# Optimization experiments

Measured on AMD Instinct MI355X. Metric: run time of the kernel, lower is better.

The kernel has to match this reference:

```python
import math
import jax, jax.numpy as jnp
from jax import lax
import numpy as np

D_MODEL = 1024
BATCH = 2
SEQ = 8192
DEPTH = 2

HEAD_DIM = 64
MIX_WIDTH = D_MODEL
N_MIXERS = 4
HEADS_PER_MIXER = MIX_WIDTH // (N_MIXERS * HEAD_DIM)
GROUP_WIDTH = HEADS_PER_MIXER * HEAD_DIM
N_HEADS_TOTAL = N_MIXERS * HEADS_PER_MIXER
QUERY_BLOCK = 128
NUM_BUCKETS = 32
REL_MAX_DIST = 2048
DILATED_CONFIGS = ((128, 1), (512, 4), (2048, 16))
SWA_WINDOW = 128
SWA_KV_HEADS = HEADS_PER_MIXER // 2
DIFF_QK_DIM = HEAD_DIM // 2
CMP_LEN = 32
CMP_STRIDE = 16
CMP_HIDDEN = 256
SLC_BLOCK = 64
SLC_TOPK = 16
NSA_WINDOW = 512
NSA_BRANCHES = 3
RMS_EPS = 1e-6
NEG_INF = -1e30
FORCE_SELECT = 1e9
TINY = 1e-30
PROJ_SIZES = (
    GROUP_WIDTH, GROUP_WIDTH, GROUP_WIDTH,
    GROUP_WIDTH, SWA_KV_HEADS * HEAD_DIM, SWA_KV_HEADS * HEAD_DIM,
    GROUP_WIDTH, GROUP_WIDTH, GROUP_WIDTH,
    GROUP_WIDTH, HEAD_DIM, HEAD_DIM, HEAD_DIM, HEAD_DIM, HEAD_DIM, HEAD_DIM,
    HEADS_PER_MIXER * NSA_BRANCHES,
    MIX_WIDTH,
)
PROJ_WIDTH = sum(PROJ_SIZES)


def rms_norm(t, g):
    tf = t.astype(jnp.float32)
    y = tf * lax.rsqrt(jnp.mean(tf * tf, axis=-1, keepdims=True) + RMS_EPS) * g.astype(jnp.float32)
    return y.astype(t.dtype)


def t5_bucket(dist):
    n = jnp.maximum(dist, 0)
    max_exact = NUM_BUCKETS // 2
    nf = jnp.maximum(n, 1).astype(jnp.float32)
    large = max_exact + (jnp.log(nf / max_exact) / math.log(REL_MAX_DIST / max_exact)
                         * (NUM_BUCKETS - max_exact)).astype(jnp.int32)
    large = jnp.minimum(large, NUM_BUCKETS - 1)
    return jnp.where(n < max_exact, n, large)


def rel_bias(dist, table_h):
    return jnp.take(table_h, t5_bucket(dist), axis=0).astype(jnp.float32)


def masked_probs(s, valid, sink=None):
    s = jnp.where(valid, s, NEG_INF)
    m = jnp.max(s, axis=-1, keepdims=True)
    if sink is not None:
        m = jnp.maximum(m, sink)
    p = jnp.exp(s - m) * valid
    den = jnp.sum(p, axis=-1, keepdims=True)
    if sink is not None:
        den = den + jnp.exp(sink - m)
    return p, m, den


def banded_attention(q, k, v, table_h, max_dist, dist_scale=1, sink=None):
    bt, nh, seq_len, dh = q.shape
    n_prev = -(-max_dist // QUERY_BLOCK)
    nb = -(-seq_len // QUERY_BLOCK)
    pad = nb * QUERY_BLOCK - seq_len
    pad_seq = lambda t: jnp.pad(t, ((0, 0), (0, 0), (0, pad), (0, 0))).reshape(bt, nh, nb, QUERY_BLOCK, dh)
    qb = pad_seq(q)
    front = ((0, 0), (0, 0), (n_prev, 0), (0, 0), (0, 0))
    kbp = jnp.pad(pad_seq(k), front)
    vbp = jnp.pad(pad_seq(v), front)
    kk = jnp.concatenate([kbp[:, :, i:i + nb] for i in range(n_prev + 1)], axis=3)
    vv = jnp.concatenate([vbp[:, :, i:i + nb] for i in range(n_prev + 1)], axis=3)
    s = jnp.einsum('bhnqd,bhnkd->bhnqk', qb, kk).astype(jnp.float32) * (dh ** -0.5)
    qi = jnp.arange(QUERY_BLOCK)
    kj = jnp.arange((n_prev + 1) * QUERY_BLOCK) - n_prev * QUERY_BLOCK
    dist = qi[:, None] - kj[None, :]
    kpos = jnp.arange(nb)[:, None] * QUERY_BLOCK + kj[None, :]
    valid = ((dist >= 0) & (dist <= max_dist))[None] & (kpos >= 0)[:, None, :]
    s = s + rel_bias(dist * dist_scale, table_h).transpose(2, 0, 1)[:, None]
    if sink is not None:
        sink = sink.astype(jnp.float32).reshape(-1, 1, 1, 1)
    p, m, den = masked_probs(s, valid, sink)
    o = jnp.einsum('bhnqk,bhnkd->bhnqd', p, vv.astype(jnp.float32)) / den
    lse = (m + jnp.log(den))[..., 0]
    o = o.reshape(bt, nh, nb * QUERY_BLOCK, dh)[:, :, :seq_len]
    lse = lse.reshape(bt, nh, nb * QUERY_BLOCK)[:, :, :seq_len]
    return o.astype(q.dtype), lse


def dilated_attention(q, k, v, table_h):
    b, nh, s, dh = q.shape
    outs, lses = [], []
    for window, rate in DILATED_CONFIGS:
        fold = lambda t: t.reshape(b, nh, s // rate, rate, dh).transpose(0, 3, 1, 2, 4).reshape(b * rate, nh, s // rate, dh)
        o, lse = banded_attention(fold(q), fold(k), fold(v), table_h, window // rate, dist_scale=rate)
        outs.append(o.reshape(b, rate, nh, s // rate, dh).transpose(0, 2, 3, 1, 4).reshape(b, nh, s, dh).astype(jnp.float32))
        lses.append(lse.reshape(b, rate, nh, s // rate).transpose(0, 2, 3, 1).reshape(b, nh, s))
    wts = jax.nn.softmax(jnp.stack(lses, axis=0), axis=0)
    return jnp.sum(wts[..., None] * jnp.stack(outs, axis=0), axis=0).astype(q.dtype)


def diff_attention(q, k, v, lam, table_h):
    b, nh, s, _, dq = q.shape
    dv = v.shape[-1]
    kpos = jnp.arange(s)
    vf = v.astype(jnp.float32)
    lam = lam.astype(jnp.float32)

    def block(n):
        qb = lax.dynamic_slice_in_dim(q, n * QUERY_BLOCK, QUERY_BLOCK, axis=2)
        sc = jnp.einsum('bhqcd,bhkcd->bhcqk', qb, k).astype(jnp.float32) * (dq ** -0.5)
        qpos = n * QUERY_BLOCK + jnp.arange(QUERY_BLOCK)
        dist = qpos[:, None] - kpos[None, :]
        sc = sc + rel_bias(dist, table_h).transpose(2, 0, 1)[:, None]
        p, _, den = masked_probs(sc, dist >= 0)
        p = p / den
        a = p[:, :, 0] - lam * p[:, :, 1]
        return jnp.einsum('bhqk,bhkd->bhqd', a, vf)

    o = lax.map(block, jnp.arange(s // QUERY_BLOCK))
    return o.transpose(1, 2, 0, 3, 4).reshape(b, nh, s, dv)


def compress(t, pos, w1, b1, w2, b2):
    b, s, dh = t.shape
    chunks = t.reshape(b, s // CMP_STRIDE, CMP_STRIDE, dh)
    blocks = jnp.concatenate([chunks[:, :-1], chunks[:, 1:]], axis=2) + pos
    blocks = blocks.reshape(b, blocks.shape[1], CMP_LEN * dh)
    return jax.nn.gelu(blocks @ w1 + b1) @ w2 + b2


def nsa_attention(q, k_c, v_c, k_s, v_s, k_w, v_w, gates, cmp_pos, cmp_w1, cmp_b1, cmp_w2, cmp_b2, k_gains, table_h):
    b, nh, s, dh = q.shape
    scale = dh ** -0.5
    kc = rms_norm(compress(k_c, cmp_pos[0], cmp_w1[0], cmp_b1[0], cmp_w2[0], cmp_b2[0]), k_gains[0])
    vc = compress(v_c, cmp_pos[1], cmp_w1[1], cmp_b1[1], cmp_w2[1], cmp_b2[1]).astype(jnp.float32)
    n_cmp = kc.shape[1]
    cmp_end = jnp.arange(n_cmp) * CMP_STRIDE + CMP_LEN - 1
    n_blk = s // SLC_BLOCK
    n_sel = min(SLC_TOPK, n_blk)
    blk_ids = jnp.arange(n_blk)
    overlap = ((cmp_end[:, None] - CMP_LEN + 1 < (blk_ids[None, :] + 1) * SLC_BLOCK)
               & (cmp_end[:, None] >= blk_ids[None, :] * SLC_BLOCK)).astype(jnp.float32)
    ks_blocks = rms_norm(k_s, k_gains[1]).reshape(b, n_blk, SLC_BLOCK, dh)
    vs_blocks = v_s.reshape(b, n_blk, SLC_BLOCK, dh)
    b_idx = jnp.arange(b)[:, None, None]

    def chunk(n):
        qb = lax.dynamic_slice_in_dim(q, n * QUERY_BLOCK, QUERY_BLOCK, axis=2)
        qpos = n * QUERY_BLOCK + jnp.arange(QUERY_BLOCK)
        cdist = qpos[:, None] - cmp_end[None, :]
        sc = jnp.einsum('bhqd,bcd->bhqc', qb, kc).astype(jnp.float32) * scale
        sc = sc + rel_bias(cdist, table_h).transpose(2, 0, 1)
        p, _, den = masked_probs(sc, cdist >= 0)
        p = p / jnp.maximum(den, TINY)
        o_cmp = jnp.einsum('bhqc,bcd->bhqd', p, vc)
        imp = jnp.einsum('bhqc,cj->bqj', p, overlap)
        cur = qpos // SLC_BLOCK
        forced = (blk_ids == 0) | (blk_ids == cur[:, None]) | (blk_ids == cur[:, None] - 1)
        imp = jnp.where(forced, FORCE_SELECT, jnp.where(blk_ids <= cur[:, None], imp, NEG_INF))
        _, idx = lax.top_k(imp, n_sel)
        ks = ks_blocks[b_idx, idx].reshape(b, QUERY_BLOCK, n_sel * SLC_BLOCK, dh)
        vs = vs_blocks[b_idx, idx].reshape(b, QUERY_BLOCK, n_sel * SLC_BLOCK, dh)
        kpos = (idx[..., None] * SLC_BLOCK + jnp.arange(SLC_BLOCK)).reshape(b, QUERY_BLOCK, n_sel * SLC_BLOCK)
        sdist = qpos[None, :, None] - kpos
        ss = jnp.einsum('bhqd,bqkd->bhqk', qb, ks).astype(jnp.float32) * scale
        ss = ss + jnp.moveaxis(rel_bias(sdist, table_h), -1, 1)
        p2, _, den2 = masked_probs(ss, (sdist >= 0)[:, None])
        o_slc = jnp.einsum('bhqk,bqkd->bhqd', p2, vs.astype(jnp.float32)) / den2
        return o_cmp, o_slc

    o_cmp, o_slc = lax.map(chunk, jnp.arange(s // QUERY_BLOCK))
    unblock = lambda o: o.transpose(1, 2, 0, 3, 4).reshape(b, nh, s, dh)
    kw = jnp.repeat(rms_norm(k_w, k_gains[2])[:, None], nh, axis=1)
    vw = jnp.repeat(v_w[:, None], nh, axis=1)
    o_win, _ = banded_attention(q, kw, vw, table_h, NSA_WINDOW - 1)
    g = jax.nn.sigmoid(gates.astype(jnp.float32))
    o = g[..., 0:1] * unblock(o_cmp) + g[..., 1:2] * unblock(o_slc) + g[..., 2:3] * o_win.astype(jnp.float32)
    return o.astype(q.dtype)


def setup_inputs(seed: int = 0) -> dict:
    key = jax.random.key(seed)
    ks = jax.random.split(key, 15)
    nrm = lambda k, shape, sc: sc * jax.random.normal(k, shape, jnp.float32)
    return {
        'x': nrm(ks[0], (BATCH, SEQ, D_MODEL), 1.0),
        'rel_bias_table': nrm(ks[1], (NUM_BUCKETS, N_HEADS_TOTAL), 0.5),
        'norm_w': 1.0 + nrm(ks[2], (DEPTH, D_MODEL), 0.02),
        'w_in': nrm(ks[3], (DEPTH, D_MODEL, PROJ_WIDTH), D_MODEL ** -0.5),
        'w_out': nrm(ks[4], (DEPTH, MIX_WIDTH, D_MODEL), MIX_WIDTH ** -0.5),
        'qk_gain': 1.0 + nrm(ks[5], (DEPTH, 8, HEAD_DIM), 0.02),
        'qk_gain_diff': 1.0 + nrm(ks[6], (DEPTH, 2, DIFF_QK_DIM), 0.02),
        'attn_sinks': nrm(ks[7], (DEPTH, HEADS_PER_MIXER), 1.0),
        'diff_lambda': nrm(ks[8], (DEPTH, 4, DIFF_QK_DIM), 0.1),
        'diff_subln': 1.0 + nrm(ks[9], (DEPTH, HEAD_DIM), 0.02),
        'cmp_pos': nrm(ks[10], (DEPTH, 2, CMP_LEN, HEAD_DIM), 0.02),
        'cmp_w1': nrm(ks[11], (DEPTH, 2, CMP_LEN * HEAD_DIM, CMP_HIDDEN), (CMP_LEN * HEAD_DIM) ** -0.5),
        'cmp_b1': nrm(ks[12], (DEPTH, 2, CMP_HIDDEN), 0.02),
        'cmp_w2': nrm(ks[13], (DEPTH, 2, CMP_HIDDEN, HEAD_DIM), CMP_HIDDEN ** -0.5),
        'cmp_b2': nrm(ks[14], (DEPTH, 2, HEAD_DIM), 0.02),
    }


def reference(x, rel_bias_table, norm_w, w_in, w_out, qk_gain, qk_gain_diff, attn_sinks, diff_lambda,
              diff_subln, cmp_pos, cmp_w1, cmp_b1, cmp_w2, cmp_b2):
    b, s, _ = x.shape
    split_points = np.cumsum(PROJ_SIZES)[:-1]
    tables = [rel_bias_table[:, m * HEADS_PER_MIXER:(m + 1) * HEADS_PER_MIXER] for m in range(N_MIXERS)]
# ... rest of the reference not shown
```

## Files before the change

kernel.hip:

```cpp
#include <hip/hip_runtime.h>
#include <stdint.h>
#include <math.h>

typedef unsigned short bf16_t;
__device__ __forceinline__ float bf2f(bf16_t v) { return __uint_as_float((unsigned)v << 16); }
__device__ __forceinline__ bf16_t f2bf(float f) { unsigned u = __float_as_uint(f); return (bf16_t)((u + 0x7fffu + ((u >> 16) & 1u)) >> 16); }

constexpr int NB = 2, S = 8192, DM = 1024, MROWS = NB * S, PW = 3724, HP = 3840;
constexpr int C_AQ = 0, C_AK = 256, C_AV = 512, C_BQ = 768, C_BK = 1024, C_BV = 1152, C_CQ = 1280, C_CK = 1536, C_CV = 1792,
              C_DQ = 2048, C_KC = 2304, C_VC = 2368, C_KS = 2432, C_VS = 2496, C_KW = 2560, C_VW = 2624, C_GT = 2688, C_SILU = 2816;
constexpr float EPS = 1e-6f;
__device__ __forceinline__ int opq(int v) { asm volatile("" : "+v"(v)); return v; }

__device__ __forceinline__ int t5_bucket(int n) {
    if (n < 16) return n < 0 ? 0 : n;
    int b = 16;
    b += (n >= 22); b += (n >= 30); b += (n >= 40); b += (n >= 54); b += (n >= 73); b += (n >= 99); b += (n >= 134); b += (n >= 182);
    b += (n >= 246); b += (n >= 332); b += (n >= 450); b += (n >= 609); b += (n >= 825); b += (n >= 1117); b += (n >= 1513);
    return b;
}

__device__ __forceinline__ void k_rmsnorm(const int wave, const int lane, const float* __restrict__ x, const float* __restrict__ g, bf16_t* __restrict__ xn) {
    if (wave >= MROWS) return;
    const float4* xr = (const float4*)(x + (size_t)wave * DM);
// ... 622 lines not shown
            DIFF_STAGE_LOAD(t);
            bf16x8 pa0, pa1, pb0, pb1;
            diff_p1(DIFF_TP(64 * t), buf, 0, qf, lane, pa0, pa1, pb0, pb1);
            diff_p2(buf, 0, lane, pa0, pa1, pb0, pb1, dn1, dn2, o1, o2);
            diff_p1(DIFF_TP(64 * t + 32), buf, 1, qf, lane, pa0, pa1, pb0, pb1);
            diff_p2(buf, 1, lane, pa0, pa1, pb0, pb1, dn1, dn2, o1, o2);
            stage_write(lds + nxt * KVB, sr, srow, sch);
            __syncthreads();
            cur = nxt;
        }
    } else {
        const bf16x8 zero8 = (bf16x8){0, 0, 0, 0, 0, 0, 0, 0};
        bf16x8 qa0 = zero8, qa1 = zero8, qb0 = zero8, qb1 = zero8;
        int cur = 0, prv = 0;
        __builtin_amdgcn_s_setprio(1);
        for (int t = 0; t < ntl; ++t) {
            LAS unsigned char* buf = lds + cur * KVB;
            const int nxt = cur == 2 ? 0 : cur + 1;
            DIFF_STAGE_LOAD(t);
            diff_p2(lds + prv * KVB, 1, lane, qa0, qa1, qb0, qb1, dn1, dn2, o1, o2);
            bf16x8 pa0, pa1, pb0, pb1;
            diff_p1(DIFF_TP(64 * t), buf, 0, qf, lane, pa0, pa1, pb0, pb1);
            diff_p2(buf, 0, lane, pa0, pa1, pb0, pb1, dn1, dn2, o1, o2);
            diff_p1(DIFF_TP(64 * t + 32), buf, 1, qf, lane, qa0, qa1, qb0, qb1);
            stage_write(lds + nxt * KVB, sr, srow, sch);
            __syncthreads();
            prv = cur; cur = nxt;
        }
        diff_p2(lds + prv * KVB, 1, lane, qa0, qa1, qb0, qb1, dn1, dn2, o1, o2);
        __builtin_amdgcn_s_setprio(0);
    }
    __syncthreads();
#undef DIFF_TP
#undef DIFF_STAGE_LOAD
    const float g0 = P.subln[lane & 31] * (1.f - P.lambda_init), g1 = P.subln[32 + (lane & 31)] * (1.f - P.lambda_init);
    const int ycol = 512 + 64 * P.hd;
#pragma unroll
    for (int r = 0; r < 16; ++r) {
        const int qi = crow(r, h);
        const float i1 = __builtin_amdgcn_rcpf(dn1[r]), i2 = P.lam * __builtin_amdgcn_rcpf(dn2[r]);
        const float a0 = o1[0][r] * i1 - o2[0][r] * i2, a1 = o1[1][r] * i1 - o2[1][r] * i2;
        float ss = a0 * a0 + a1 * a1;
        ss += __shfl_xor(ss, 1); ss += __shfl_xor(ss, 2); ss += __shfl_xor(ss, 4); ss += __shfl_xor(ss, 8); ss += __shfl_xor(ss, 16);
        const float rs = rsqrtf(ss * (1.f / 64.f) + 1e-6f);
        const size_t trow = (size_t)(q0w + qi);
        const bf16_t* sp = P.Hb + trow * HP + C_SILU + ycol;
        bf16_t* yp = P.Y + (P.brow + trow) * DM + ycol;
        yp[lane & 31] = f2bf(a0 * rs * g0 * bf2f(sp[lane & 31]));
        yp[32 + (lane & 31)] = f2bf(a1 * rs * g1 * bf2f(sp[32 + (lane & 31)]));
    }
}
struct CmpArgs {
    const bf16_t* Hb;
    int col;
    int rt;
    const float* pos;
    const bf16_t* W1T;
    const float* b1;
    const bf16_t* W2T;
    const float* b2;
    const float* gain;
    bf16_t* OUT;
};
__device__ __forceinline__ void cmp_unit(LAS unsigned char* lds, const CmpArgs& P) {
    const int tid = opq(threadIdx.x), lane = tid & 63, w = __builtin_amdgcn_readfirstlane(tid >> 6), h = lane >> 5;
    LAS unsigned char* hidl = lds + L_KV;
    LAS float* ssx = (LAS float*)(lds + L_KV + 32768 - 512);
    LAS unsigned char* abuf = lds + L_TAB;
    f32x16 acc = (f32x16){};
    const bf16_t* w1p = P.W1T + (size_t)w * (8 * 16 * 64 * 8) + lane * 8;
    u32x4 araw[2]; f32x4 apos[2][2];
#define CMP_ALOAD(ch) do { _Pragma("unroll") for (int q_ = 0; q_ < 2; ++q_) { const int p_ = tid + 512 * q_, row_ = p_ >> 5, kc_ = p_ & 31; \
        int ir_ = 32 * P.rt + row_; if (ir_ > 510) ir_ = 510; const int tok_ = 4 * (ch) + (kc_ >> 3), d_ = 8 * (kc_ & 7); \
        araw[q_] = *(const u32x4*)(P.Hb + (size_t)(16 * ir_ + tok_) * HP + P.col + d_); \
        apos[q_][0] = *(const f32x4*)(P.pos + tok_ * 64 + d_); apos[q_][1] = *(const f32x4*)(P.pos + tok_ * 64 + d_ + 4); } } while (0)
#define CMP_AWRITE(bufi) do { _Pragma("unroll") for (int q_ = 0; q_ < 2; ++q_) { const int p_ = tid + 512 * q_, row_ = p_ >> 5, kc_ = p_ & 31; u32x4 aw_; \
        aw_.x = cvtpk(__uint_as_float(araw[q_].x << 16) + apos[q_][0][0], __uint_as_float(araw[q_].x & 0xffff0000u) + apos[q_][0][1]); \
        aw_.y = cvtpk(__uint_as_float(araw[q_].y << 16) + apos[q_][0][2], __uint_as_float(araw[q_].y & 0xffff0000u) + apos[q_][0][3]); \
        aw_.z = cvtpk(__uint_as_float(araw[q_].z << 16) + apos[q_][1][0], __uint_as_float(araw[q_].z & 0xffff0000u) + apos[q_][1][1]); \
        aw_.w = cvtpk(__uint_as_float(araw[q_].w << 16) + apos[q_][1][2], __uint_as_float(araw[q_].w & 0xffff0000u) + apos[q_][1][3]); \
        *(LAS u32x4*)(abuf + (bufi) * 16896 + row_ * 528 + kc_ * 16) = aw_; } } while (0)
    CMP_ALOAD(0); CMP_AWRITE(0);
    __syncthreads();
    for (int ch = 0; ch < 8; ++ch) {
        const int cn = ch + 1 < 8 ? ch + 1 : ch;
        CMP_ALOAD(cn);
        const LAS unsigned char* ab = abuf + (ch & 1) * 16896 + (lane & 31) * 528 + 16 * h;
        bf16x8 bfr[16];
#pragma unroll
        for (int ks = 0; ks < 16; ++ks) bfr[ks] = *(const bf16x8*)(w1p + (ch * 16 + ks) * 512);
#pragma unroll
        for (int ks = 0; ks < 16; ++ks) {
            const bf16x8 af = *(const LAS bf16x8*)(ab + 32 * ks);
            acc = __builtin_amdgcn_mfma_f32_32x32x16_bf16(af, bfr[ks], acc, 0, 0, 0);
        }
        CMP_AWRITE((ch + 1) & 1);
        __syncthreads();
    }
#undef CMP_ALOAD
#undef CMP_AWRITE
    {
        const int j = 32 * w + (lane & 31); const float bb = P.b1[j];
#pragma unroll
        for (int r = 0; r < 16; ++r) {
            const float x = acc[r] + bb;
            const float u = 0.7978845608028654f * (x + 0.044715f * x * x * x);
            const float th = 1.f - 2.f / (1.f + __expf(2.f * u));
            const float gl = 0.5f * x * (1.f + th);
            *(LAS bf16_t*)(hidl + crow(r, h) * 528 + j * 2) = f2bf(gl);
        }
    }
    __syncthreads();
    float outv[16]; float ssp[16];
    if (w < 2) {
        f32x16 a2 = (f32x16){};
        const bf16_t* w2p = P.W2T + (size_t)(32 * w + (lane & 31)) * 256 + 8 * h;
#pragma unroll
        for (int ks = 0; ks < 16; ++ks) {
            const bf16x8 af = *(const LAS bf16x8*)(hidl + (lane & 31) * 528 + (16 * ks + 8 * h) * 2);
            const bf16x8 bfr = *(const bf16x8*)(w2p + 16 * ks);
            a2 = __builtin_amdgcn_mfma_f32_32x32x16_bf16(af, bfr, a2, 0, 0, 0);
        }
        const float bb = P.b2[32 * w + (lane & 31)];
#pragma unroll
        for (int r = 0; r < 16; ++r) {
            outv[r] = a2[r] + bb;
            float ss = outv[r] * outv[r];
            ss += __shfl_xor(ss, 1); ss += __shfl_xor(ss, 2); ss += __shfl_xor(ss, 4); ss += __shfl_xor(ss, 8); ss += __shfl_xor(ss, 16);
            ssp[r] = ss;
            if ((lane & 31) == 0) ssx[w * 32 + crow(r, h)] = ss;
        }
    }
    __syncthreads();
    if (w < 2) {
        const int d = 32 * w + (lane & 31);
        const float gn = P.gain ? P.gain[d] : 1.f;
#pragma unroll
        for (int r = 0; r < 16; ++r) {
            const int row = 32 * P.rt + crow(r, h);
            float v = outv[r];
            if (P.gain) { const float tot = ssx[crow(r, h)] + ssx[32 + crow(r, h)]; v = v * rsqrtf(tot * (1.f / 64.f) + 1e-6f) * gn; }
            if (row <= 510) P.OUT[(size_t)row * 64 + d] = f2bf(v);
        }
    }
    __syncthreads();
}

struct NsaArgs {
    const bf16_t* Hb; size_t brow; int qb;
    const bf16_t* KC; const bf16_t* VC;
    const float* bias;
    const float* Mv;
    bf16_t* Y; unsigned* cdone;
};
constexpr int GTOP = 2015, GTS = 2519, WTOP = 549, WTS = 588, DEAD = 4 * GTS + 4 * WTS;
__device__ __forceinline__ void nsa_unit(LAS unsigned char* lds, const NsaArgs& P) {
    const int tid = opq(threadIdx.x), lane = tid & 63, w = __builtin_amdgcn_readfirstlane(tid >> 6), hh = lane >> 5;
    const int n = lane & 31, q8 = n >> 2, hd = n & 3;
    LAS float* tg = (LAS float*)(lds + L_TAB);
    LAS float* tw = tg + 4 * GTS;
    LAS float* dead = tg + DEAD;
    LAS float* impw = (LAS float*)(lds + L_IMP) + w * 1024;
    LAS unsigned* selw = (LAS unsigned*)(lds + L_SEL) + w * 32;
    LAS unsigned* uni = (LAS unsigned*)(lds + L_SEL) + 256;
    LAS float* ws_ = (LAS float*)(lds + L_WSCR) + w * 256;
    LAS float* sbh = (LAS float*)(lds + L_SB);
    if (tid < 128) sbh[tid] = (P.bias[(tid & 31) * 16 + (tid >> 5)] - P.Mv[tid >> 5]) * LOG2E;
    __syncthreads();
    for (int e = tid; e < 4 * GTS; e += 512) { const int hq = e / GTS, j = e % GTS, dist = GTOP - j;
        tg[e] = dist >= 0 ? sbh[hq * 32 + t5_bucket(dist)] : -1e30f; }
    for (int e = tid; e < 4 * WTS; e += 512) { const int hq = e / WTS, j = e % WTS, dist = WTOP - j;
        tw[e] = (dist >= 0 && dist <= 511) ? sbh[hq * 32 + t5_bucket(dist)] : -1e30f; }
    if (tid < 64) dead[tid] = -1e30f;
    for (int e = lane; e < 1024; e += 64) impw[e] = 0.f;
    if (tid < 4) uni[tid] = 0u;
    const float cfar = sbh[hd * 32 + 31];
    const int tq = 64 * P.qb + 8 * w + q8;
    const int twmin = 64 * P.qb + 8 * w, twmax = twmin + 7;
    bf16x8 qf[4];
    {
        const bf16_t* qp = P.Hb + (size_t)tq * HP + C_DQ + 64 * hd + 8 * hh;
#pragma unroll
        for (int s = 0; s < 4; ++s) qf[s] = *(const bf16x8*)(qp + 16 * s);
        asm volatile("" : "+v"(qf[0]), "+v"(qf[1]), "+v"(qf[2]), "+v"(qf[3]));
    }
    {
        const bf16_t* gp = P.Hb + (size_t)tq * HP + C_GT + 3 * hd;
        if (hh == 0) { ws_[n] = bf2f(gp[0]); ws_[32 + n] = bf2f(gp[1]); ws_[64 + n] = bf2f(gp[2]); }
    }
    const int srow = tid >> 3, sch = tid & 7;
    StageRegs sr;
    f32x16 o[2], outv[2];
    float den = 0.f;
    o[0] = (f32x16){}; o[1] = (f32x16){};
    {
        const int kt0 = P.qb >= 8 ? P.qb - 8 : 0, nkt = P.qb - kt0 + 1;
        {
            const bf16_t* rp = P.Hb + (size_t)(64 * kt0 + srow) * HP;
            stage_load(sr, rp + C_KW, rp + C_VW, true, sch);
            stage_write(lds + L_KV, sr, srow, sch);
        }
        __syncthreads();
        for (int t = 0; t < nkt; ++t) {
            LAS unsigned char* buf = lds + L_KV + (t & 1) * KVB;
            if (t + 1 < nkt) { const bf16_t* rp = P.Hb + (size_t)(64 * (kt0 + t + 1) + srow) * HP; stage_load(sr, rp + C_KW, rp + C_VW, true, sch); }
#pragma unroll
            for (int sub = 0; sub < 2; ++sub) {
                const int kb = 64 * (kt0 + t) + 32 * sub;
                if (kb <= twmax && kb + 31 >= twmin - 511) {
                    f32x16 acc;
                    const LAS float* tb = tw + hd * WTS + (WTOP - (tq - kb - 4 * hh));
#pragma unroll
                    for (int r = 0; r < 16; ++r) acc[r] = tb[(r & 3) + 8 * (r >> 2)];
                    qk_sub<0, 4>(acc, buf, sub, qf, lane);
#pragma unroll
                    for (int r = 0; r < 1; ++r) den += exp_sum16(acc);
                    bf16x8 pa0, pa1; pack_p(acc, pa0, pa1);
                    pv_sub(o, buf, sub, pa0, pa1, lane);
                }
            }
            if (t + 1 < nkt) stage_write(lds + L_KV + ((t + 1) & 1) * KVB, sr, srow, sch);
            __syncthreads();
        }
    }
    {
        const float dt = den + __shfl_xor(den, 32);
        if (hh == 0) ws_[128 + n] = __builtin_amdgcn_rcpf(dt);
        asm volatile("s_waitcnt lgkmcnt(0)" ::: "memory");
#pragma unroll
        for (int r = 0; r < 16; ++r) { const int nn = crow(r, hh); const float gi = ws_[64 + nn] * ws_[128 + nn]; outv[0][r] = o[0][r] * gi; outv[1][r] = o[1][r] * gi; }
    }
    if (opq(threadIdx.x) == 128) {
        unsigned sp = 0;
        while (__hip_atomic_load(P.cdone, __ATOMIC_RELAXED, __HIP_MEMORY_SCOPE_AGENT) < 64u) { __builtin_amdgcn_s_sleep(2); if (++sp > (1u << 24)) break; }
        __builtin_amdgcn_fence(__ATOMIC_ACQUIRE, "agent"); asm volatile("s_waitcnt vmcnt(0)" ::: "memory");
    }
    __syncthreads();
    const int tlast = 64 * P.qb + 63;
    const int ntc = tlast >= 31 ? (((tlast - 31) >> 4) >> 6) + 1 : 0;
    float invden = 0.f; den = 0.f;
    o[0] = (f32x16){}; o[1] = (f32x16){};
    for (int pass = 0; pass < 2; ++pass) {
        if (ntc > 0) {
            __syncthreads();
            stage_load(sr, P.KC + (size_t)srow * 64, P.VC + (size_t)srow * 64, true, sch);
            stage_write(lds + L_KV, sr, srow, sch);
            __syncthreads();
            for (int t = 0; t < ntc; ++t) {
                LAS unsigned char* buf = lds + L_KV + (t & 1) * KVB;
                if (t + 1 < ntc) stage_load(sr, P.KC + (size_t)(64 * (t + 1) + srow) * 64, P.VC + (size_t)(64 * (t + 1) + srow) * 64, true, sch);
#pragma unroll
                for (int sub = 0; sub < 2; ++sub) {
                    const int cb = 64 * t + 32 * sub;
                    if (16 * cb + 31 <= twmax) {
                        f32x16 acc;
                        const int dmin = twmin - 16 * (cb + 31) - 31;
                        if (dmin >= 1513) acc = splat16(cfar);
                        else {
                            const LAS float* tb = tg + hd * GTS + (GTOP - (tq - 31 - 16 * cb - 64 * hh));
#pragma unroll
                            for (int r = 0; r < 16; ++r) acc[r] = tb[16 * ((r & 3) + 8 * (r >> 2))];
                        }
                        qk_sub<0, 4>(acc, buf, sub, qf, lane);
#pragma unroll
                        for (int r = 0; r < 16; ++r) acc[r] = __builtin_amdgcn_exp2f(acc[r]);
                        if (pass == 0) {
#pragma unroll
                            for (int r = 0; r < 16; ++r) { den += acc[r]; asm volatile("" : "+v"(den)); }
                        } else {
#pragma unroll
                            for (int r = 0; r < 16; ++r) acc[r] *= invden;
#pragma unroll
                            for (int g = 0; g < 4; ++g) {
                                float G = (acc[4 * g] + acc[4 * g + 1]) + (acc[4 * g + 2] + acc[4 * g + 3]), C = acc[4 * g + 3];
                                G += __shfl_xor(G, 1); G += __shfl_xor(G, 2); C += __shfl_xor(C, 1); C += __shfl_xor(C, 2);
                                if (hd == 0) {
                                    const int j = (cb >> 2) + 2 * g + hh;
                                    __hip_atomic_fetch_add(impw + q8 * 128 + j, G, __ATOMIC_RELAXED, __HIP_MEMORY_SCOPE_WORKGROUP);
                                    if (j + 1 < 128) __hip_atomic_fetch_add(impw + q8 * 128 + j + 1, C, __ATOMIC_RELAXED, __HIP_MEMORY_SCOPE_WORKGROUP);
                                }
                            }
                            bf16x8 pa0, pa1; pack_p(acc, pa0, pa1);
                            pv_sub(o, buf, sub, pa0, pa1, lane);
                        }
                    }
                }
                if (t + 1 < ntc) stage_write(lds + L_KV + ((t + 1) & 1) * KVB, sr, srow, sch);
                __syncthreads();
            }
        }
        if (pass == 0) { const float dt = den + __shfl_xor(den, 32); invden = dt > 0.f ? 1.f / dt : 0.f; }
    }
    asm volatile("s_waitcnt lgkmcnt(0)" ::: "memory");
#pragma unroll
    for (int r = 0; r < 16; ++r) { const float g0 = ws_[crow(r, hh)]; outv[0][r] += o[0][r] * g0; outv[1][r] += o[1][r] * g0; }
    {
        const int qsel = lane >> 3, sb = lane & 7;
        unsigned key[16];
#pragma unroll
        for (int i4 = 0; i4 < 4; ++i4) {
            const f32x4 v = *(const LAS f32x4*)(impw + qsel * 128 + sb * 16 + 4 * i4);
#pragma unroll
            for (int e = 0; e < 4; ++e) {
                const int j = sb * 16 + 4 * i4 + e;
                const bool forced = (j == 0) | (j == P.qb) | (j == P.qb - 1);
                key[4 * i4 + e] = forced ? 0xFFFFFFFFu : (j <= P.qb ? __float_as_uint(v[e]) + 1u : 0u);
            }
        }
        unsigned T = 0u;
        for (int bit = 31; bit >= 0; --bit) {
            const unsigned cand = T | (1u << bit);
            int cnt = 0;
#pragma unroll
            for (int i = 0; i < 16; ++i) cnt += key[i] >= cand ? 1 : 0;
            cnt += __shfl_xor(cnt, 1); cnt += __shfl_xor(cnt, 2); cnt += __shfl_xor(cnt, 4);
            if (cnt >= 16) T = cand;
        }
        int cgt = 0, ceq = 0;
#pragma unroll
        for (int i = 0; i < 16; ++i) { cgt += key[i] > T ? 1 : 0; ceq += key[i] == T ? 1 : 0; }
        int cg = cgt; cg += __shfl_xor(cg, 1); cg += __shfl_xor(cg, 2); cg += __shfl_xor(cg, 4);
        int pre = 0;
#pragma unroll
        for (int k = 0; k < 8; ++k) { const int v = __shfl(ceq, (lane & ~7) + k); if (k < sb) pre += v; }
        int need = 16 - cg - pre;
        unsigned bits = 0u;
#pragma unroll
        for (int i = 0; i < 16; ++i) {
            const int j = sb * 16 + i;
            bool s_ = key[i] > T;
            if (key[i] == T) { if (need > 0) { s_ = true; } --need; }
            if (s_ && j <= P.qb) bits |= 1u << i;
        }
        const unsigned other = __shfl_xor(bits, 1);
        const unsigned word = (sb & 1) ? ((bits << 16) | other) : (bits | (other << 16));
        if ((sb & 1) == 0) { selw[qsel * 4 + (sb >> 1)] = word; __hip_atomic_fetch_or(uni + (sb >> 1), word, __ATOMIC_RELAXED, __HIP_MEMORY_SCOPE_WORKGROUP); }
    }
    __syncthreads();
    unsigned lm0 = selw[q8 * 4 + 0], lm1 = selw[q8 * 4 + 1], lm2 = selw[q8 * 4 + 2], lm3 = selw[q8 * 4 + 3];
    unsigned wm0 = 0, wm1 = 0, wm2 = 0, wm3 = 0;
#pragma unroll
    for (int k = 0; k < 8; ++k) { wm0 |= selw[k * 4 + 0]; wm1 |= selw[k * 4 + 1]; wm2 |= selw[k * 4 + 2]; wm3 |= selw[k * 4 + 3]; }
    wm0 = __builtin_amdgcn_readfirstlane(wm0); wm1 = __builtin_amdgcn_readfirstlane(wm1); wm2 = __builtin_amdgcn_readfirstlane(wm2); wm3 = __builtin_amdgcn_readfirstlane(wm3);
    const unsigned um0 = __builtin_amdgcn_readfirstlane(uni[0]), um1 = __builtin_amdgcn_readfirstlane(uni[1]), um2 = __builtin_amdgcn_readfirstlane(uni[2]), um3 = __builtin_amdgcn_readfirstlane(uni[3]);
#define NSA_WORD(a0, a1, a2, a3, j) ((j) < 32 ? (a0) : ((j) < 64 ? (a1) : ((j) < 96 ? (a2) : (a3))))
#define NSA_NEXT(j, res) do { int _j = (j); res = 128; while (_j < 128) { const unsigned _w = NSA_WORD(um0, um1, um2, um3, _j) >> (_j & 31); if (_w) { res = _j + __builtin_ctz(_w); break; } _j = (_j | 31) + 1; } } while (0)
    o[0] = (f32x16){}; o[1] = (f32x16){}; den = 0.f;
#define NSA_SLC_COMPUTE(JJ, BUF) do { \
        if ((NSA_WORD(wm0, wm1, wm2, wm3, (JJ)) >> ((JJ) & 31)) & 1u) { \
            const bool lsel = (NSA_WORD(lm0, lm1, lm2, lm3, (JJ)) >> ((JJ) & 31)) & 1u; \
            _Pragma("unroll") for (int sub = 0; sub < 2; ++sub) { \
                const int kb = 64 * (JJ) + 32 * sub; \
                if (kb <= twmax) { \
                    f32x16 acc; \
                    if (twmin - kb - 31 >= 1513) acc = splat16(lsel ? cfar : -1e30f); \
                    else { const LAS float* tb = lsel ? tg + hd * GTS + (GTOP - (tq - kb - 4 * hh)) : dead; \
                        _Pragma("unroll") for (int r = 0; r < 16; ++r) acc[r] = tb[(r & 3) + 8 * (r >> 2)]; } \
                    qk_sub<0, 4>(acc, (BUF), sub, qf, lane); \
                    den += exp_sum16(acc); \
                    bf16x8 pa0, pa1; pack_p(acc, pa0, pa1); \
                    pv_sub(o, (BUF), sub, pa0, pa1, lane); \
                } } } } while (0)
#define NSA_SLC_LOAD(JJ, SR) do { const bf16_t* rp_ = P.Hb + (size_t)(64 * (JJ) + srow) * HP; stage_load(SR, rp_ + C_KS, rp_ + C_VS, true, sch); } while (0)
    {
        StageRegs srB;
        LAS unsigned char* pb0 = lds + L_KV; LAS unsigned char* pb1 = lds + L_IMP;
        int ja, jb2; NSA_NEXT(0, ja); jb2 = 128; if (ja < 128) { NSA_NEXT(ja + 1, jb2); }
        if (ja < 128) { NSA_SLC_LOAD(ja, sr); stage_write(pb0, sr, srow, sch); }
        if (jb2 < 128) { NSA_SLC_LOAD(jb2, srB); stage_write(pb0 + KVB, srB, srow, sch); }
        __syncthreads();
        int p = 0;
        while (ja < 128) {
            LAS unsigned char* cb = p ? pb1 : pb0; LAS unsigned char* nbuf = p ? pb0 : pb1;
            int na = 128, nb = 128;
            if (jb2 < 128) { NSA_NEXT(jb2 + 1, na); }
            if (na < 128) { NSA_NEXT(na + 1, nb); }
            if (na < 128) NSA_SLC_LOAD(na, sr);
            if (nb < 128) NSA_SLC_LOAD(nb, srB);
            NSA_SLC_COMPUTE(ja, cb);
            if (jb2 < 128) NSA_SLC_COMPUTE(jb2, cb + KVB);
            if (na < 128) stage_write(nbuf, sr, srow, sch);
            if (nb < 128) stage_write(nbuf + KVB, srB, srow, sch);
            __syncthreads();
            ja = na; jb2 = nb; p ^= 1;
        }
    }
#undef NSA_SLC_COMPUTE
#undef NSA_SLC_LOAD
    {
        const float dt = den + __shfl_xor(den, 32);
        if (hh == 0) ws_[96 + n] = 1.f / dt;
        asm volatile("s_waitcnt lgkmcnt(0)" ::: "memory");
#pragma unroll
        for (int r = 0; r < 16; ++r) { const float gi = ws_[32 + crow(r, hh)] * ws_[96 + crow(r, hh)]; outv[0][r] += o[0][r] * gi; outv[1][r] += o[1][r] * gi; }
    }
    {
#pragma unroll
        for (int r = 0; r < 16; ++r) {
            const int nn = crow(r, hh);
            const size_t trow = (size_t)(64 * P.qb + 8 * w + (nn >> 2));
            const int ycol = 768 + 64 * (nn & 3);
            const bf16_t* sp = P.Hb + trow * HP + C_SILU + ycol;
            bf16_t* yp = P.Y + (P.brow + trow) * DM + ycol;
            yp[n] = f2bf(outv[0][r] * bf2f(sp[n]));
            yp[32 + n] = f2bf(outv[1][r] * bf2f(sp[32 + n]));
        }
    }
    __syncthreads();
#undef NSA_WORD
#undef NSA_NEXT
}
}

#define XB_TMO      128
#define XB_XCNT(j)  (256  + 64 * (j))
#define XB_XSUB(j)  (1280 + 64 * (j))
#define XB_XGEN(j)  (2304 + 64 * (j))
#define XB_TOP      3328
#define XB_TOPGEN   3392
#define XCD_BAR_WORDS 3456
#define XB_SPIN_CAP (1u << 22)
__device__ __forceinline__ unsigned xb_ld(unsigned* p)              { return __hip_atomic_load(p, __ATOMIC_RELAXED, __HIP_MEMORY_SCOPE_AGENT); }
__device__ __forceinline__ unsigned xb_add(unsigned* p, unsigned v) { return __hip_atomic_fetch_add(p, v, __ATOMIC_RELAXED, __HIP_MEMORY_SCOPE_AGENT); }
__device__ __forceinline__ unsigned xb_xcc_id() { return (unsigned)__builtin_amdgcn_s_getreg((3 << 11) | 20) & 0xFu; }
#define XB_SPIN(cond, bar) do { unsigned _sp = 0; while (cond) { __builtin_amdgcn_s_sleep(1); \
    if ((++_sp & 255u) == 0u) { if (xb_ld(&(bar)[XB_TMO])) break; if (_sp > XB_SPIN_CAP) { atomicAdd(&(bar)[XB_TMO], 1u); break; } } } } while (0)
struct XcdBarrier { unsigned* bar; unsigned x; volatile LAS unsigned* st; };
__device__ __forceinline__ XcdBarrier xcd_barrier_post(unsigned* bar, volatile LAS unsigned* st) {
    XcdBarrier b; b.bar = bar; b.x = xb_xcc_id(); b.st = st;
    if (threadIdx.x == 0) (void)xb_add(&bar[XB_XCNT(b.x)], 1u);
    return b;
}
__device__ __forceinline__ void xcd_barrier_complete(unsigned* bar, unsigned x, unsigned& nloc, unsigned& nx) {
    const unsigned G = gridDim.x * gridDim.y * gridDim.z;
    unsigned sum, cnt, mine, sp = 0u;
    for (;;) {
        sum = 0u; cnt = 0u; mine = 0u;
#pragma unroll
        for (unsigned j = 0; j < 16; ++j) { const unsigned c = xb_ld(&bar[XB_XCNT(j)]); sum += c; cnt += (c > 0u) ? 1u : 0u; mine = (j == x) ? c : mine; }
        if (sum == G) break;
        __builtin_amdgcn_s_sleep(1);
        if ((++sp & 255u) == 0u) { if (xb_ld(&bar[XB_TMO])) break; if (sp > XB_SPIN_CAP) { atomicAdd(&bar[XB_TMO], 1u); break; } }
    }
    nloc = mine > 0u ? mine : 1u; nx = cnt > 0u ? cnt : 1u;
}
__device__ __forceinline__ void xcd_barrier(const XcdBarrier& b) {
    asm volatile("s_waitcnt vmcnt(0)" ::: "memory");
    __syncthreads();
    if (threadIdx.x == 0) {
        unsigned* bar = b.bar;
        __builtin_amdgcn_s_waitcnt(0);
        unsigned nloc = b.st[0], nx = b.st[1];
        if (nloc == 0u) { xcd_barrier_complete(bar, b.x, nloc, nx); b.st[0] = nloc; b.st[1] = nx; }
        const unsigned old = xb_add(&bar[XB_XSUB(b.x)], 1u);
        const unsigned gen = old / nloc;
        if (old + 1u == (gen + 1u) * nloc) {
            __builtin_amdgcn_fence(__ATOMIC_RELEASE, "agent");
            asm volatile("s_waitcnt vmcnt(0)" ::: "memory");
            const unsigned og = xb_add(&bar[XB_TOP], 1u);
            const unsigned tg = og / nx;
            if (og + 1u == (tg + 1u) * nx) xb_add(&bar[XB_TOPGEN], 1u);
            else XB_SPIN(xb_ld(&bar[XB_TOPGEN]) == tg, bar);
            __builtin_amdgcn_fence(__ATOMIC_ACQUIRE, "agent");
            xb_add(&bar[XB_XGEN(b.x)], 1u);
            asm volatile("s_waitcnt vmcnt(0)" ::: "memory");
        } else {
            XB_SPIN(xb_ld(&bar[XB_XGEN(b.x)]) == gen, bar);
            __builtin_amdgcn_fence(__ATOMIC_ACQUIRE, "agent");
            asm volatile("s_waitcnt vmcnt(0)" ::: "memory");
        }
    }
    __syncthreads();
}

constexpr int NT = 512, LDS_BYTES = 147456, MISC_OFF = 131072 + 320;
#ifndef R_C
#define R_C 1
#endif
#ifndef R_D
#define R_D 1
#endif
#ifndef R_AB
#define R_AB 1
#endif
#ifndef R_G1
#define R_G1 1
#endif
constexpr size_t MiB = 1u << 20;
constexpr size_t WS_CTL = 0, CTL_ZERO_BYTES = 65536;
constexpr size_t WS_H = 2 * MiB, WS_XN = 124 * MiB, WS_T0 = 158 * MiB, WS_IMP = 208 * MiB, WS_SEL = 217 * MiB, WS_HID = 218 * MiB, WS_KC = 221 * MiB, WS_VC = 222 * MiB, WS_WIN = 224 * MiB, WS_WOUT = 240 * MiB, WS_MX = 1 * MiB, WS_DA = 245 * MiB, WS_CW1 = 246 * MiB, WS_CW2 = 250 * MiB, WS_RSS = 251 * MiB;

struct Args { const float* in[15]; float* out; unsigned char* ws; };

__global__ void __launch_bounds__(NT, 2) mega_fwd(Args args) {
    extern __shared__ __attribute__((aligned(16))) unsigned char lds[];
    const int tid = threadIdx.x, lane = tid & 63, wid = tid >> 6;
    const int G = gridDim.x, bid = blockIdx.x;
    volatile LAS unsigned* MISC = (volatile LAS unsigned*)((LAS unsigned char*)lds + MISC_OFF);
    if (tid < 32) MISC[tid] = 0u;
    __syncthreads();
    unsigned char* ws = args.ws;
    XcdBarrier bar = xcd_barrier_post((unsigned*)(ws + WS_CTL) + 4096, MISC + 8);
    const float* x = args.in[0]; const float* tab = args.in[1]; const float* norm_w = args.in[2];
    const float* w_in = args.in[3]; const float* w_out = args.in[4]; const float* qk_gain = args.in[5];
    const float* qk_gain_diff = args.in[6]; const float* sinks = args.in[7]; const float* diff_lambda = args.in[8];
    const float* diff_subln = args.in[9]; const float* cmp_pos = args.in[10]; const float* cmp_w1 = args.in[11];
    const float* cmp_b1 = args.in[12]; const float* cmp_w2 = args.in[13]; const float* cmp_b2 = args.in[14];
    float* out = args.out;
    bf16_t* H = (bf16_t*)(ws + WS_H);
    bf16_t* XN = (bf16_t*)(ws + WS_XN); bf16_t* Y = XN;
    float* T0 = (float*)(ws + WS_T0);
    float* OC = T0; float* OS_ = T0 + (size_t)MROWS * 256; float* OW = T0 + (size_t)MROWS * 512; float* CT = T0;
    float* IMP = (float*)(ws + WS_IMP); unsigned* SEL = (unsigned*)(ws + WS_SEL); float* HID = (float*)(ws + WS_HID);
    float* KC = (float*)(ws + WS_KC); float* VC = (float*)(ws + WS_VC);
    const int GT = G * NT, GW = G * 8;
    bf16_t* WinT = (bf16_t*)(ws + WS_WIN); bf16_t* WoutT = (bf16_t*)(ws + WS_WOUT);
#define GRID_BAR() do { XcdBarrier b2_ = bar; asm volatile("" : "+s"(b2_.x)); xcd_barrier(b2_); } while (0)
    {
        LAS float* scr = (LAS float*)((LAS unsigned char*)lds + wid * 16384);
        const int gw0 = bid * 8 + wid;
        constexpr int I_IN = 16 * 120, I_OUT = 16 * 32, I_C1 = 32 * 8, I_C2 = 4 * 2, I_L = I_IN + I_OUT + 2 * I_C1 + 2 * I_C2, NITEMS = 2 * I_L;
        bf16_t* CW1T = (bf16_t*)(ws + WS_CW1); bf16_t* CW2T = (bf16_t*)(ws + WS_CW2);
        for (int it = gw0; it < NITEMS; it += GW) {
            const int l = it / I_L; int r = it % I_L;
            if (r < I_IN) { p0_transpose_item<0>(w_in + (size_t)l * DM * PW, WinT + (size_t)l * HP * DM, scr, r, lane); continue; } r -= I_IN;
            if (r < I_OUT) { p0_transpose_item<1>(w_out + (size_t)l * DM * DM, WoutT + (size_t)l * DM * DM, scr, r, lane); continue; } r -= I_OUT;
            if (r < 2 * I_C1) { const int kv = r / I_C1; p0_transpose_item<2>(cmp_w1 + (size_t)(l * 2 + kv) * 2048 * 256, CW1T + (size_t)(l * 2 + kv) * 256 * 2048, scr, r % I_C1, lane, 2048, 256); continue; } r -= 2 * I_C1;
            { const int kv = r / I_C2; p0_transpose_item<1>(cmp_w2 + (size_t)(l * 2 + kv) * 256 * 64, CW2T + (size_t)(l * 2 + kv) * 64 * 256, scr, r % I_C2, lane, 256, 64); }
        }
        if (bid == 1 && tid < 256) { bf16_t* KCb = (bf16_t*)(ws + WS_KC); KCb[(size_t)(tid >> 6) * 512 * 64 + 511 * 64 + (tid & 63)] = 0; }
        for (int w = gw0; w < MROWS; w += GW) k_rmsnorm(w, lane, x, norm_w, XN);
        for (int v = bid * NT + tid; v < MROWS; v += GT) ((unsigned long long*)(ws + WS_RSS))[v] = 0ull;
        if (bid == 0 && wid == 0) {
            float* MX = (float*)(ws + WS_MX);
            for (int l = 0; l < 2; ++l) {
                float mg[8];
#pragma unroll
                for (int i = 0; i < 8; ++i) { float v = fabsf(qk_gain[l * 512 + i * 64 + lane]);
#pragma unroll
                    for (int o = 1; o < 64; o <<= 1) v = fmaxf(v, __shfl_xor(v, o));
                    mg[i] = v; }
                float md0 = lane < 32 ? fabsf(qk_gain_diff[l * 64 + lane]) : 0.f, md1 = lane < 32 ? fabsf(qk_gain_diff[l * 64 + 32 + lane]) : 0.f;
#pragma unroll
                for (int o = 1; o < 64; o <<= 1) { md0 = fmaxf(md0, __shfl_xor(md0, o)); md1 = fmaxf(md1, __shfl_xor(md1, o)); }
                for (int gh = 0; gh < 16; ++gh) {
                    float mb = lane < 32 ? fabsf(tab[lane * 16 + gh]) : 0.f;
#pragma unroll
                    for (int o = 1; o < 64; o <<= 1) mb = fmaxf(mb, __shfl_xor(mb, o));
                    const int grp = gh >> 2, hh = gh & 3; float Mv;
                    if (grp == 0) Mv = 8.f * mg[0] * mg[1] + mb;
                    else if (grp == 1) Mv = fmaxf(8.f * mg[2] * mg[3] + mb, sinks[l * 4 + hh]);
                    else if (grp == 2) Mv = 5.656854249f * md0 * md1 + mb;
                    else Mv = 8.f * mg[4] * fmaxf(mg[5], fmaxf(mg[6], mg[7])) + mb;
                    if (lane == 0) MX[l * 16 + gh] = Mv;
                }
                float s1 = lane < 32 ? diff_lambda[l * 128 + lane] * diff_lambda[l * 128 + 32 + lane] : 0.f;
                float s2 = lane < 32 ? diff_lambda[l * 128 + 64 + lane] * diff_lambda[l * 128 + 96 + lane] : 0.f;
#pragma unroll
                for (int o = 1; o < 64; o <<= 1) { s1 += __shfl_xor(s1, o); s2 += __shfl_xor(s2, o); }
                const float lambda_init = 0.8f - 0.6f * expf(-0.3f * (float)l);
                if (lane == 0) { MX[32 + l] = expf(s1) - expf(s2) + lambda_init; MX[34 + l] = lambda_init; }
            }
        }
    }
    GRID_BAR();
#pragma unroll 1
    for (int l = 0; l < 2; ++l) {
        const float* xprev = l == 0 ? x : out;
        { pg8::Gemm g{XN, WinT + (size_t)l * HP * DM, MROWS, HP, DM}; pg8::StaticOrder So; So.init(MROWS, HP, G, bid);
          pg8::EpiProj E{H, qk_gain + l * 512, qk_gain_diff + l * 64, l == 0 ? nullptr : (const float*)(ws + WS_RSS)};
          for (int rep = 0; rep < R_G1; ++rep) pg8::gemm_phase<pg8::EpiProj, pg8::StaticOrder, true, true>((LAS unsigned char*)lds, g, So, E); }
        GRID_BAR();
        {
            const float* MX = (const float*)(ws + WS_MX);
            bf16_t* OA = (bf16_t*)(ws + WS_T0); float* DA = (float*)(ws + WS_DA);
            bf16_t* KCb = (bf16_t*)(ws + WS_KC);
            const bf16_t* CW1T = (const bf16_t*)(ws + WS_CW1); const bf16_t* CW2T = (const bf16_t*)(ws + WS_CW2);
            LAS unsigned* qw = (LAS unsigned*)((LAS unsigned char*)lds + att::L_Q);
            unsigned* qctr = (unsigned*)(ws + WS_CTL) + 8192 + 128 * l;
            unsigned* cdone = qctr + 64;
            constexpr int B0 = 64, B1 = B0 + 160 * R_C, B2 = B1 + 256 * R_D, B3 = B2 + 96 * R_C, B4 = B3 + 768 * R_AB, NUV = B4 + 256 * R_AB;
            for (;;) {
                if (opq(threadIdx.x) == 0) *qw = atomicAdd(qctr, 1u);
                __syncthreads();
                const int uv = (int)*qw;
                __syncthreads();
                if (uv >= NUV) break;
                int u;
                if (uv < B0) u = uv; else if (uv < B1) u = 64 + (uv - B0) / R_C; else if (uv < B2) u = 224 + (uv - B1) / R_D; else if (uv < B3) u = 480 + (uv - B2) / R_C;
                else if (uv < B4) u = 576 + (uv - B3) / R_AB; else u = 1344 + (uv - B4) / R_AB;
                if (u < 64) {
                    const int kv = u >> 5, b = (u >> 4) & 1, rt = u & 15;
                    att::CmpArgs P; P.Hb = H + (size_t)b * S * HP; P.col = kv == 0 ? C_KC : C_VC; P.rt = rt;
                    P.pos = cmp_pos + (size_t)(l * 2 + kv) * 2048; P.W1T = CW1T + (size_t)(l * 2 + kv) * 256 * 2048; P.b1 = cmp_b1 + (l * 2 + kv) * 256;
                    P.W2T = CW2T + (size_t)(l * 2 + kv) * 64 * 256; P.b2 = cmp_b2 + (l * 2 + kv) * 64; P.gain = kv == 0 ? qk_gain + l * 512 + 5 * 64 : nullptr;
                    P.OUT = KCb + (size_t)(kv * NB + b) * 512 * 64;
                    att::cmp_unit((LAS unsigned char*)lds, P);
                    asm volatile("s_waitcnt vmcnt(0)" ::: "memory");
                    __syncthreads();
                    if (opq(threadIdx.x) == 64) { __builtin_amdgcn_fence(__ATOMIC_RELEASE, "agent"); asm volatile("s_waitcnt vmcnt(0)" ::: "memory");
                        __hip_atomic_fetch_add(cdone, 1u, __ATOMIC_RELAXED, __HIP_MEMORY_SCOPE_AGENT); }
                    __syncthreads();
                } else if ((u >= 64 && u < 224) || (u >= 480 && u < 576)) {
                    int qb, bh;
                    if (u < 224) { qb = 31 - ((u - 64) >> 3); bh = (u - 64) & 7; } else { qb = 11 - ((u - 480) >> 3); bh = (u - 480) & 7; }
                    const int b = bh >> 2, hd = bh & 3;
                    att::DiffArgs P; P.Hb = H + (size_t)b * S * HP; P.hd = hd; P.qb = qb; P.brow = (size_t)b * S;
                    P.bias = tab + 8 + hd; P.M = MX[l * 16 + 8 + hd]; P.lam = MX[32 + l]; P.lambda_init = MX[34 + l]; P.subln = diff_subln + l * 64; P.Y = Y;
                    att::diff_unit((LAS unsigned char*)lds, P);
                } else if (u < 480) {
                    const int idx = u - 224, qb64 = 127 - (idx >> 1), b = idx & 1;
                    att::NsaArgs P; P.Hb = H + (size_t)b * S * HP; P.brow = (size_t)b * S; P.qb = qb64;
                    P.KC = KCb + (size_t)(0 * NB + b) * 512 * 64; P.VC = KCb + (size_t)(1 * NB + b) * 512 * 64;
                    P.bias = tab + 12; P.Mv = MX + l * 16 + 12; P.Y = Y; P.cdone = cdone;
                    att::nsa_unit((LAS unsigned char*)lds, P);
                } else if (u < 1344) {
                    const int v = u - 576, cfg = v >> 8, b = (v >> 7) & 1, hd = (v >> 5) & 3, ti = v & 31;
                    const int rate = cfg == 0 ? 1 : (cfg == 1 ? 4 : 16), tpc = 32 / rate;
                    att::BandArgs P; P.Hb = H + (size_t)b * S * HP; P.cq = C_AQ + 64 * hd; P.ck = C_AK + 64 * hd; P.cv = C_AV + 64 * hd;
                    P.rate = rate; P.cls = ti / tpc; P.f0 = (ti % tpc) * 256; P.maxd = 128; P.bias = tab + hd; P.M = MX[l * 16 + hd]; P.sinkterm = 0.f;
                    P.OA = OA + (size_t)cfg * MROWS * 256; P.DA = DA + (size_t)cfg * MROWS * 4; P.Y = nullptr; P.ycol = 0; P.hd = hd; P.brow = (size_t)b * S;
                    att::banded_unit<0>((LAS unsigned char*)lds, P);
                } else {
                    const int v = u - 1344, b = (v >> 7) & 1, hd = (v >> 5) & 3, ti = v & 31;
                    att::BandArgs P; P.Hb = H + (size_t)b * S * HP; P.cq = C_BQ + 64 * hd; P.ck = C_BK + 64 * (hd >> 1); P.cv = C_BV + 64 * (hd >> 1);
                    P.rate = 1; P.cls = 0; P.f0 = ti * 256; P.maxd = 127; P.bias = tab + 4 + hd; P.M = MX[l * 16 + 4 + hd];
                    P.sinkterm = __expf(sinks[l * 4 + hd] - P.M);
                    P.OA = nullptr; P.DA = nullptr; P.Y = Y; P.ycol = 256 + 64 * hd; P.hd = hd; P.brow = (size_t)b * S;
                    att::banded_unit<1>((LAS unsigned char*)lds, P);
                }
            }
        }
        GRID_BAR();
        {
            const bf16_t* OA = (const bf16_t*)(ws + WS_T0); const float* DA = (const float*)(ws + WS_DA);
            for (int v = (bid * NT + opq(threadIdx.x)); v < MROWS * 32; v += GT) {
                const int row = v >> 5, hd = (v >> 3) & 3, c8 = v & 7;
                float acc8[8] = {0.f, 0.f, 0.f, 0.f, 0.f, 0.f, 0.f, 0.f}; float dsum = 0.f;
#pragma unroll
                for (int cfg = 0; cfg < 3; ++cfg) {
                    const float dn = DA[((size_t)cfg * MROWS + row) * 4 + hd]; dsum += dn;
                    const uint4 r4 = *(const uint4*)(OA + ((size_t)cfg * MROWS + row) * 256 + hd * 64 + c8 * 8);
                    acc8[0] += dn * __uint_as_float(r4.x << 16); acc8[1] += dn * __uint_as_float(r4.x & 0xffff0000u);
                    acc8[2] += dn * __uint_as_float(r4.y << 16); acc8[3] += dn * __uint_as_float(r4.y & 0xffff0000u);
                    acc8[4] += dn * __uint_as_float(r4.z << 16); acc8[5] += dn * __uint_as_float(r4.z & 0xffff0000u);
                    acc8[6] += dn * __uint_as_float(r4.w << 16); acc8[7] += dn * __uint_as_float(r4.w & 0xffff0000u);
                }
                const float inv = 1.f / dsum;
                const uint4 s4 = *(const uint4*)(H + (size_t)row * HP + C_SILU + hd * 64 + c8 * 8);
                uint4 o4;
                o4.x = (unsigned)f2bf(acc8[0] * inv * __uint_as_float(s4.x << 16)) | ((unsigned)f2bf(acc8[1] * inv * __uint_as_float(s4.x & 0xffff0000u)) << 16);
                o4.y = (unsigned)f2bf(acc8[2] * inv * __uint_as_float(s4.y << 16)) | ((unsigned)f2bf(acc8[3] * inv * __uint_as_float(s4.y & 0xffff0000u)) << 16);
                o4.z = (unsigned)f2bf(acc8[4] * inv * __uint_as_float(s4.z << 16)) | ((unsigned)f2bf(acc8[5] * inv * __uint_as_float(s4.z & 0xffff0000u)) << 16);
                o4.w = (unsigned)f2bf(acc8[6] * inv * __uint_as_float(s4.w << 16)) | ((unsigned)f2bf(acc8[7] * inv * __uint_as_float(s4.w & 0xffff0000u)) << 16);
                *(uint4*)(Y + (size_t)row * DM + hd * 64 + c8 * 8) = o4;
            }
        }
        GRID_BAR();
        { pg8::Gemm g{Y, WoutT + (size_t)l * DM * DM, MROWS, DM, DM}; pg8::StaticOrder So; So.init(MROWS, DM, G, bid);
          pg8::EpiOut E{xprev, out, (LAS float*)((LAS unsigned char*)lds + 132096), l == 0 ? XN : nullptr, norm_w + DM, (float*)(ws + WS_RSS)};
          pg8::gemm_phase<pg8::EpiOut, pg8::StaticOrder, true, true>((LAS unsigned char*)lds, g, So, E); }
        if (l == 0) GRID_BAR();
    }
}

extern "C" void kernel_launch(void* const* d_in, const int* in_sizes, int n_in, void* d_out, int out_size, void* d_ws, size_t ws_size, hipStream_t stream) {
    static int grid = 0;
    if (grid == 0) {
        int dev = 0, cus = 0;
        (void)hipGetDevice(&dev);
        (void)hipDeviceGetAttribute(&cus, hipDeviceAttributeMultiprocessorCount, dev);
        (void)hipFuncSetAttribute((const void*)mega_fwd, hipFuncAttributeMaxDynamicSharedMemorySize, LDS_BYTES);
        grid = cus > 0 ? cus : 256;
    }
    (void)hipMemsetAsync((char*)d_ws + WS_CTL, 0, CTL_ZERO_BYTES, stream);
    Args a{};
    for (int i = 0; i < 15; ++i) a.in[i] = (const float*)d_in[i];
    a.out = (float*)d_out; a.ws = (unsigned char*)d_ws;
    hipLaunchKernelGGL(mega_fwd, dim3(grid), dim3(NT), LDS_BYTES, stream, a);
}
```

Baseline: 1.211 ms.

## Deepen NSA selected-block prefetch pipeline and spill partial outputs to scratch

Restructures the NSA selected-branch loop so global loads for selected KV blocks are issued two iterations ahead, using four register stage sets instead of two. This is meant to hide global memory latency behind compute. To free the registers this needs, the partial output accumulators from the earlier branches are written to a per-block global scratch buffer and read back at the end. The cost is extra register pressure from the added stage sets plus global scratch traffic. Loads for out-of-range indices are clamped to block 0, which adds some wasted loads.

```diff
diff --git a/kernel.hip b/kernel.hip
--- a/kernel.hip
+++ b/kernel.hip
@@ -798,6 +798,7 @@
     const float* bias;
     const float* Mv;
     bf16_t* Y; unsigned* cdone;
+    float* scr;
 };
 constexpr int GTOP = 2015, GTS = 2519, WTOP = 549, WTS = 588, DEAD = 4 * GTS + 4 * WTS;
 __device__ __forceinline__ void nsa_unit(LAS unsigned char* lds, const NsaArgs& P) {
@@ -940,6 +941,11 @@
     asm volatile("s_waitcnt lgkmcnt(0)" ::: "memory");
 #pragma unroll
     for (int r = 0; r < 16; ++r) { const float g0 = ws_[crow(r, hh)]; outv[0][r] += o[0][r] * g0; outv[1][r] += o[1][r] * g0; }
+    {
+        float* sp = P.scr + tid;
+#pragma unroll
+        for (int r = 0; r < 16; ++r) { sp[r * 512] = outv[0][r]; sp[(16 + r) * 512] = outv[1][r]; }
+    }
     {
         const int qsel = lane >> 3, sb = lane & 7;
         unsigned key[16];
@@ -1009,27 +1015,37 @@
                 } } } } while (0)
 #define NSA_SLC_LOAD(JJ, SR) do { const bf16_t* rp_ = P.Hb + (size_t)(64 * (JJ) + srow) * HP; stage_load(SR, rp_ + C_KS, rp_ + C_VS, true, sch); } while (0)
     {
-        StageRegs srB;
         LAS unsigned char* pb0 = lds + L_KV; LAS unsigned char* pb1 = lds + L_IMP;
-        int ja, jb2; NSA_NEXT(0, ja); jb2 = 128; if (ja < 128) { NSA_NEXT(ja + 1, jb2); }
-        if (ja < 128) { NSA_SLC_LOAD(ja, sr); stage_write(pb0, sr, srow, sch); }
-        if (jb2 < 128) { NSA_SLC_LOAD(jb2, srB); stage_write(pb0 + KVB, srB, srow, sch); }
+        StageRegs a0, a1, b0, b1;
+#define NSA_PAIR(prev, ra, rb) do { ra = 128; if ((prev) < 128) { NSA_NEXT((prev) + 1, ra); } rb = 128; if (ra < 128) { NSA_NEXT(ra + 1, rb); } } while (0)
+#define NSA_SLC_LOADC(JJ, SR) do { const int jc_ = (JJ) < 128 ? (JJ) : 0; NSA_SLC_LOAD(jc_, SR); } while (0)
+        int ca, cb_, n1a, n1b, n2a, n2b, n3a, n3b;
+        NSA_NEXT(0, ca); cb_ = 128; if (ca < 128) { NSA_NEXT(ca + 1, cb_); }
+        NSA_PAIR(cb_, n1a, n1b); NSA_PAIR(n1b, n2a, n2b);
+        NSA_SLC_LOADC(ca, b0); NSA_SLC_LOADC(cb_, b1);
+        NSA_SLC_LOADC(n1a, a0); NSA_SLC_LOADC(n1b, a1);
+        stage_write(pb0, b0, srow, sch); stage_write(pb0 + KVB, b1, srow, sch);
+        NSA_SLC_LOADC(n2a, b0); NSA_SLC_LOADC(n2b, b1);
         __syncthreads();
-        int p = 0;
-        while (ja < 128) {
-            LAS unsigned char* cb = p ? pb1 : pb0; LAS unsigned char* nbuf = p ? pb0 : pb1;
-            int na = 128, nb = 128;
-            if (jb2 < 128) { NSA_NEXT(jb2 + 1, na); }
-            if (na < 128) { NSA_NEXT(na + 1, nb); }
-            if (na < 128) NSA_SLC_LOAD(na, sr);
-            if (nb < 128) NSA_SLC_LOAD(nb, srB);
-            NSA_SLC_COMPUTE(ja, cb);
-            if (jb2 < 128) NSA_SLC_COMPUTE(jb2, cb + KVB);
-            if (na < 128) stage_write(nbuf, sr, srow, sch);
-            if (nb < 128) stage_write(nbuf + KVB, srB, srow, sch);
+        for (;;) {
+            NSA_SLC_COMPUTE(ca, pb0);
+            if (cb_ < 128) NSA_SLC_COMPUTE(cb_, pb0 + KVB);
+            stage_write(pb1, a0, srow, sch); stage_write(pb1 + KVB, a1, srow, sch);
+            NSA_PAIR(n2b, n3a, n3b);
+            NSA_SLC_LOADC(n3a, a0); NSA_SLC_LOADC(n3b, a1);
             __syncthreads();
-            ja = na; jb2 = nb; p ^= 1;
-        }
+            if (n1a >= 128) break;
+            NSA_SLC_COMPUTE(n1a, pb1);
+            if (n1b < 128) NSA_SLC_COMPUTE(n1b, pb1 + KVB);
+            stage_write(pb0, b0, srow, sch); stage_write(pb0 + KVB, b1, srow, sch);
+            int n4a, n4b; NSA_PAIR(n3b, n4a, n4b);
+            NSA_SLC_LOADC(n4a, b0); NSA_SLC_LOADC(n4b, b1);
+            __syncthreads();
+            if (n2a >= 128) break;
+            ca = n2a; cb_ = n2b; n1a = n3a; n1b = n3b; n2a = n4a; n2b = n4b;
+        }
+#undef NSA_PAIR
+#undef NSA_SLC_LOADC
     }
 #undef NSA_SLC_COMPUTE
 #undef NSA_SLC_LOAD
@@ -1037,8 +1053,9 @@
         const float dt = den + __shfl_xor(den, 32);
         if (hh == 0) ws_[96 + n] = 1.f / dt;
         asm volatile("s_waitcnt lgkmcnt(0)" ::: "memory");
-#pragma unroll
-        for (int r = 0; r < 16; ++r) { const float gi = ws_[32 + crow(r, hh)] * ws_[96 + crow(r, hh)]; outv[0][r] += o[0][r] * gi; outv[1][r] += o[1][r] * gi; }
+        const float* sp = P.scr + tid;
+#pragma unroll
+        for (int r = 0; r < 16; ++r) { const float gi = ws_[32 + crow(r, hh)] * ws_[96 + crow(r, hh)]; outv[0][r] = sp[r * 512] + o[0][r] * gi; outv[1][r] = sp[(16 + r) * 512] + o[1][r] * gi; }
     }
     {
 #pragma unroll
@@ -1134,6 +1151,7 @@
 #endif
 constexpr size_t MiB = 1u << 20;
 constexpr size_t WS_CTL = 0, CTL_ZERO_BYTES = 65536;
+constexpr size_t WS_NSCR = 184 * MiB;
 constexpr size_t WS_H = 2 * MiB, WS_XN = 124 * MiB, WS_T0 = 158 * MiB, WS_IMP = 208 * MiB, WS_SEL = 217 * MiB, WS_HID = 218 * MiB, WS_KC = 221 * MiB, WS_VC = 222 * MiB, WS_WIN = 224 * MiB, WS_WOUT = 240 * MiB, WS_MX = 1 * MiB, WS_DA = 245 * MiB, WS_CW1 = 246 * MiB, WS_CW2 = 250 * MiB, WS_RSS = 251 * MiB;
 
 struct Args { const float* in[15]; float* out; unsigned char* ws; };
@@ -1258,7 +1276,7 @@
                     const int idx = u - 224, qb64 = 127 - (idx >> 1), b = idx & 1;
                     att::NsaArgs P; P.Hb = H + (size_t)b * S * HP; P.brow = (size_t)b * S; P.qb = qb64;
                     P.KC = KCb + (size_t)(0 * NB + b) * 512 * 64; P.VC = KCb + (size_t)(1 * NB + b) * 512 * 64;
-                    P.bias = tab + 12; P.Mv = MX + l * 16 + 12; P.Y = Y; P.cdone = cdone;
+                    P.bias = tab + 12; P.Mv = MX + l * 16 + 12; P.Y = Y; P.cdone = cdone; P.scr = (float*)(ws + WS_NSCR) + (size_t)bid * 16384;
                     att::nsa_unit((LAS unsigned char*)lds, P);
                 } else if (u < 1344) {
                     const int v = u - 576, cfg = v >> 8, b = (v >> 7) & 1, hd = (v >> 5) & 3, ti = v & 31;
```

Result: no change. 1.188 ms (-1.9%).
